# Optimization experiments

Hardware: AMD Instinct MI355X
Metric: run time of the kernel (lower is better)

The kernel has to match this reference:

```python
import math
import jax
import jax.numpy as jnp
from jax import lax


D_MODEL = 1024
BATCH = 4
SEQ = 4096
DEPTH = 4

GRID_W = 64
CTX_LEN = 256
QBLOCK = 128

DIFF_HEADS = 4
DIFF_QK_DIM = 64
DIFF_V_DIM = 2 * DIFF_QK_DIM
DIFF_WIDTH = DIFF_HEADS * DIFF_V_DIM

S5_WIDTH = 512
S5_GROUP = 16
S5_GROUPS = S5_WIDTH // S5_GROUP
S5_STATE = 64

WIN_Q_HEADS = 8
WIN_KV_HEADS = 2
WIN_HEAD_DIM = 64
WIN_GROUP = WIN_Q_HEADS // WIN_KV_HEADS
WIN_WIDTH = WIN_Q_HEADS * WIN_HEAD_DIM
WINDOW = 128

ROPE_DIM = 64
N_BRANCHES = 3
D_FF = 4 * D_MODEL
ROPE_BASE = 10000.0
EPS = 1e-6
NEG_INF = -1e30

IN_WIDTHS = (2 * DIFF_HEADS * DIFF_QK_DIM, 2 * DIFF_HEADS * DIFF_QK_DIM, DIFF_WIDTH, S5_WIDTH,
             WIN_WIDTH, WIN_KV_HEADS * WIN_HEAD_DIM, WIN_KV_HEADS * WIN_HEAD_DIM, N_BRANCHES * D_MODEL)
D_IN = sum(IN_WIDTHS)


def _in_offsets():
    offs, acc = [], 0
    for w in IN_WIDTHS[:-1]:
        acc += w
        offs.append(acc)
    return offs


def rms_norm(x, g):
    xf = x.astype(jnp.float32)
    y = xf * lax.rsqrt(jnp.mean(jnp.square(xf), -1, keepdims=True) + EPS)
    return (y * g.astype(jnp.float32)).astype(x.dtype)


def axial_rope(rows, head_dim):
    n_freq = head_dim // 4
    inv = ROPE_BASE ** (-jnp.arange(n_freq, dtype=jnp.float32) / n_freq)
    r = jnp.repeat(jnp.arange(rows, dtype=jnp.float32), GRID_W)
    col = jnp.tile(jnp.arange(GRID_W, dtype=jnp.float32), rows)
    ang = jnp.concatenate([r[:, None] * inv, col[:, None] * inv], -1)
    return jnp.cos(ang), jnp.sin(ang)


def apply_rope(x, cos, sin):
    bshape = (1, x.shape[1]) + (1,) * (x.ndim - 3) + (cos.shape[-1],)
    cos = cos.reshape(bshape)
    sin = sin.reshape(bshape)
    x1, x2 = jnp.split(x.astype(jnp.float32), 2, -1)
    return jnp.concatenate([x1 * cos - x2 * sin, x2 * cos + x1 * sin], -1).astype(x.dtype)


def diff_attention(q_lat, k_lat, v_lat, q_ctx, k_ctx, v_ctx, cos, sin, q_g, k_g, lam, lam_init, out_g, need_ctx):
    b, n, _ = q_lat.shape
    nc = q_ctx.shape[1]
    sh = (2, DIFF_HEADS, DIFF_QK_DIM)
    scale = DIFF_QK_DIM ** -0.5
    ql = apply_rope(rms_norm(q_lat.reshape((b, n) + sh), q_g), cos, sin)
    kl = apply_rope(rms_norm(k_lat.reshape((b, n) + sh), k_g), cos, sin)
    kc = rms_norm(k_ctx.reshape((b, nc) + sh), k_g)
    vl = v_lat.reshape(b, n, DIFF_HEADS, DIFF_V_DIM)
    vc = v_ctx.reshape(b, nc, DIFF_HEADS, DIFF_V_DIM)
    k_all = jnp.concatenate([kc, kl], 1)
    v_all = jnp.concatenate([vc, vl], 1)

    def attend(q, k, v):
        s = jnp.einsum('bqmhd,bkmhd->bmhqk', q, k).astype(jnp.float32) * scale
        p = jax.nn.softmax(s, -1)
        p = p[:, 0] - lam * p[:, 1]
        return jnp.einsum('bhqk,bkhe->bqhe', p.astype(v.dtype), v)

    def post(o, length):
        o = rms_norm(o, out_g) * (1.0 - lam_init)
        return o.reshape(b, length, DIFF_WIDTH)

    nb = n // QBLOCK
    q_blocks = ql.reshape((b, nb, QBLOCK) + sh).swapaxes(0, 1)
    o = lax.map(lambda qb: attend(qb, k_all, v_all), q_blocks)
    y_lat = post(o.swapaxes(0, 1).reshape(b, n, DIFF_HEADS, DIFF_V_DIM), n)
    y_ctx = None
    if need_ctx:
        qc = rms_norm(q_ctx.reshape((b, nc) + sh), q_g)
        y_ctx = post(attend(qc, kc, vc), nc)
    return y_lat, y_ctx


def window_gqa(q_lat, k_lat, v_lat, q_ctx, k_ctx, v_ctx, cos, sin, q_g, k_g, sink, need_ctx):
    b, n, _ = q_lat.shape
    nc = q_ctx.shape[1]
    scale = WIN_HEAD_DIM ** -0.5
    ql = apply_rope(rms_norm(q_lat.reshape(b, n, WIN_KV_HEADS, WIN_GROUP, WIN_HEAD_DIM), q_g), cos, sin)
    kl = apply_rope(rms_norm(k_lat.reshape(b, n, WIN_KV_HEADS, WIN_HEAD_DIM), k_g), cos, sin)
    vl = v_lat.reshape(b, n, WIN_KV_HEADS, WIN_HEAD_DIM)
    kc = rms_norm(k_ctx.reshape(b, nc, WIN_KV_HEADS, WIN_HEAD_DIM), k_g)
    vc = v_ctx.reshape(b, nc, WIN_KV_HEADS, WIN_HEAD_DIM)
    sink_l = sink.astype(jnp.float32).reshape(WIN_KV_HEADS, WIN_GROUP)

    nb = n // QBLOCK
    qb = ql.reshape(b, nb, QBLOCK, WIN_KV_HEADS, WIN_GROUP, WIN_HEAD_DIM)
    pad = ((0, 0), (QBLOCK, QBLOCK), (0, 0), (0, 0))
    kp = jnp.pad(kl, pad).reshape(b, nb + 2, QBLOCK, WIN_KV_HEADS, WIN_HEAD_DIM)
    vp = jnp.pad(vl, pad).reshape(b, nb + 2, QBLOCK, WIN_KV_HEADS, WIN_HEAD_DIM)
    k_band = jnp.concatenate([kp[:, :-2], kp[:, 1:-1], kp[:, 2:]], 2)
    v_band = jnp.concatenate([vp[:, :-2], vp[:, 1:-1], vp[:, 2:]], 2)
    qi = jnp.arange(QBLOCK)
    sj = jnp.arange(3 * QBLOCK)
    key_pos = jnp.arange(nb)[:, None] * QBLOCK - QBLOCK + sj[None, :]
    rel = sj[None, :] - QBLOCK - qi[:, None]
    valid = (jnp.abs(rel) <= WINDOW)[None] & ((key_pos >= 0) & (key_pos < n))[:, None, :]

    s_band = jnp.einsum('bnqkgd,bnskd->bnkgqs', qb, k_band).astype(jnp.float32) * scale
    s_band = jnp.where(valid[None, :, None, None], s_band, NEG_INF)
    s_ctx = jnp.einsum('bnqkgd,bskd->bnkgqs', qb, kc).astype(jnp.float32) * scale
    s_sink = jnp.broadcast_to(sink_l[None, None, :, :, None, None], s_ctx.shape[:-1] + (1,))
    p = jax.nn.softmax(jnp.concatenate([s_ctx, s_band, s_sink], -1), -1).astype(vl.dtype)
    o = (jnp.einsum('bnkgqs,bskd->bnqkgd', p[..., :nc], vc)
         + jnp.einsum('bnkgqs,bnskd->bnqkgd', p[..., nc:nc + 3 * QBLOCK], v_band))
    y_lat = o.reshape(b, n, WIN_WIDTH)
    y_ctx = None
    if need_ctx:
        qc = rms_norm(q_ctx.reshape(b, nc, WIN_KV_HEADS, WIN_GROUP, WIN_HEAD_DIM), q_g)
        s = jnp.einsum('bqkgd,bskd->bkgqs', qc, kc).astype(jnp.float32) * scale
        s_sk = jnp.broadcast_to(sink_l[None, :, :, None, None], s.shape[:-1] + (1,))
        pc = jax.nn.softmax(jnp.concatenate([s, s_sk], -1), -1).astype(vc.dtype)
        y_ctx = jnp.einsum('bkgqs,bskd->bqkgd', pc[..., :nc], vc).reshape(b, nc, WIN_WIDTH)
    return y_lat, y_ctx


def s5_discretize(lam_re, lam_im, log_dt, b_re, b_im):
    dt = jnp.exp(log_dt)[:, None]
    mag = jnp.exp(lam_re * dt)
    ang = lam_im * dt
    a_re = mag * jnp.cos(ang)
    a_im = mag * jnp.sin(ang)
    den = jnp.square(lam_re) + jnp.square(lam_im)
    n_re = a_re - 1.0
    f_re = (n_re * lam_re + a_im * lam_im) / den
    f_im = (a_im * lam_re - n_re * lam_im) / den
    bb_re = f_re[..., None] * b_re - f_im[..., None] * b_im
    bb_im = f_re[..., None] * b_im + f_im[..., None] * b_re
    return a_re, a_im, bb_re, bb_im


def _ssm_combine(left, right):
    a1r, a1i, b1r, b1i = left
    a2r, a2i, b2r, b2i = right
    return (a2r * a1r - a2i * a1i, a2r * a1i + a2i * a1r,
            a2r * b1r - a2i * b1i + b2r, a2r * b1i + a2i * b1r + b2i)


def s5_scan(a_re, a_im, bu_re, bu_im, reverse, init=None):
    if init is not None:
        idx = bu_re.shape[1] - 1 if reverse else 0
        s_re, s_im = init
        bu_re = bu_re.at[:, idx].add(a_re * s_re - a_im * s_im)
        bu_im = bu_im.at[:, idx].add(a_re * s_im + a_im * s_re)
    ar = jnp.broadcast_to(a_re, bu_re.shape)
    ai = jnp.broadcast_to(a_im, bu_re.shape)
    _, _, s_re, s_im = lax.associative_scan(_ssm_combine, (ar, ai, bu_re, bu_im), reverse=reverse, axis=1)
    return s_re, s_im


def s5_readout(c_re, c_im, s_re, s_im):
    y = jnp.einsum('ghp,blgp->blgh', c_re, s_re) - jnp.einsum('ghp,blgp->blgh', c_im, s_im)
    return y.reshape(y.shape[0], y.shape[1], S5_WIDTH)


def s5_mixer(u_lat, u_ctx, lam_re, lam_im, log_dt, b_re, b_im, c_re, c_im, d_skip, w_glu, need_ctx):
    f32 = jnp.float32
    b, n, _ = u_lat.shape
    nc = u_ctx.shape[1]
    ul = u_lat.astype(f32).reshape(b, n, S5_GROUPS, S5_GROUP)
    uc = u_ctx.astype(f32).reshape(b, nc, S5_GROUPS, S5_GROUP)
    dsk = d_skip.astype(f32)
    y_lat = u_lat.astype(f32) * dsk
    y_ctx = u_ctx.astype(f32) * dsk if need_ctx else None
    for direction, reverse in ((0, False), (1, True)):
        a_re, a_im, bb_re, bb_im = s5_discretize(lam_re[direction].astype(f32), lam_im[direction].astype(f32),
                                                 log_dt[direction].astype(f32), b_re[direction].astype(f32),
                                                 b_im[direction].astype(f32))
        cr = c_re[direction].astype(f32)
        ci = c_im[direction].astype(f32)
        cs_re, cs_im = s5_scan(a_re, a_im, jnp.einsum('gph,blgh->blgp', bb_re, uc),
                               jnp.einsum('gph,blgh->blgp', bb_im, uc), reverse)
        edge = 0 if reverse else nc - 1
        ls_re, ls_im = s5_scan(a_re, a_im, jnp.einsum('gph,blgh->blgp', bb_re, ul),
                               jnp.einsum('gph,blgh->blgp', bb_im, ul), reverse,
                               init=(cs_re[:, edge], cs_im[:, edge]))
        y_lat = y_lat + s5_readout(cr, ci, ls_re, ls_im)
        if need_ctx:
            y_ctx = y_ctx + s5_readout(cr, ci, cs_re, cs_im)

    def glu(y):
        g = jax.nn.gelu(y.astype(u_lat.dtype))
        return g * jax.nn.sigmoid(g @ w_glu)

    return glu(y_lat), (glu(y_ctx) if need_ctx else None)


def setup_inputs(seed: int = 0) -> dict:
    key = jax.random.key(seed)
    ks = iter(jax.random.split(key, 48))
    f32 = jnp.float32

    def nrm(shape, scale):
        return jax.random.normal(next(ks), shape, f32) * scale

    def gain(shape):
        return 1.0 + nrm(shape, 0.02)

    L, D = DEPTH, D_MODEL
    G, P, HG = S5_GROUPS, S5_STATE, S5_GROUP
    n_idx = jnp.arange(P, dtype=f32)
    return {
        'x': nrm((BATCH, SEQ, D), 1.0),
        'c': nrm((BATCH, D), 1.0),
        'ctx': nrm((BATCH, CTX_LEN, D), 1.0),
        'c_ctx': nrm((D,), 1.0),
        'w_mod': nrm((L, D, 6 * D), 0.5 * D ** -0.5),
        'b_mod': nrm((L, 6 * D), 0.02),
        'norm1_g': gain((L, D)),
        'norm2_g': gain((L, D)),
        'w_in': nrm((L, D, D_IN), D ** -0.5),
        'diff_q_norm_g': gain((L, DIFF_QK_DIM)),
# ... rest of the reference not shown
```

## Files before the change

kernel.hip:

```cpp
#include <hip/hip_runtime.h>
#include <hip/hip_cooperative_groups.h>
#include <cstdio>
#include <cstdint>
namespace cg = cooperative_groups;

typedef unsigned short bf16_t;
typedef short bf16x8 __attribute__((ext_vector_type(8)));
typedef short bf16x4 __attribute__((ext_vector_type(4)));
typedef float f32x4 __attribute__((ext_vector_type(4)));
typedef float f32x2 __attribute__((ext_vector_type(2)));
typedef unsigned u32x4 __attribute__((ext_vector_type(4)));
typedef unsigned u32x2 __attribute__((ext_vector_type(2)));
typedef __bf16 bf2_t __attribute__((ext_vector_type(2)));

#define DI __device__ __forceinline__
#define MFMA16(a, b, c) __builtin_amdgcn_mfma_f32_16x16x32_bf16((a), (b), (c), 0, 0, 0)

constexpr int D = 1024, NB = 4, SEQ = 4096, DEPTH = 4, CTX = 256, POS = CTX + SEQ  ;
constexpr int NLAT = NB * SEQ  , NCTX = NB * CTX  , NTOK = NLAT + NCTX  ;
constexpr int DIN = 5888, DFF = 4096;
constexpr float EPS = 1e-6f;
constexpr float LOG2E = 1.4426950408889634f;
constexpr int NCH = POS / 32;

constexpr size_t SZ_W_IN = (size_t)DIN * D * 2, SZ_W_GLU = 512 * 512 * 2, SZ_W_P = 1024 * 512 * 2, SZ_W_OUT = (size_t)D * D * 2, SZ_W_FF = (size_t)D * DFF * 2;
constexpr size_t OFF_W_IN = 0;
constexpr size_t OFF_W_GLU = OFF_W_IN + SZ_W_IN;
constexpr size_t OFF_W_PD = OFF_W_GLU + SZ_W_GLU;
constexpr size_t OFF_W_PS = OFF_W_PD + SZ_W_P;
constexpr size_t OFF_W_PW = OFF_W_PS + SZ_W_P;
constexpr size_t OFF_W_OUT = OFF_W_PW + SZ_W_P;
constexpr size_t OFF_W_FF1 = OFF_W_OUT + SZ_W_OUT;
constexpr size_t OFF_W_FF2 = OFF_W_FF1 + SZ_W_FF;
constexpr size_t OFF_MODV = OFF_W_FF2 + SZ_W_FF;
constexpr size_t OFF_ROPE = OFF_MODV + (size_t)DEPTH * 5 * 6144 * 4;
constexpr size_t OFF_LAM = OFF_ROPE + 8192;
constexpr size_t OFF_H = OFF_LAM + 256;
constexpr size_t OFF_ABUF = OFF_H + (size_t)NTOK * D * 4;
constexpr size_t OFF_R1 = OFF_ABUF + (size_t)NTOK * D * 2;
constexpr size_t SZ_HEADBUF = (size_t)NB * 8 * POS * 64 * 2;
constexpr size_t OFF_QD = OFF_R1;
constexpr size_t OFF_KD = OFF_QD + SZ_HEADBUF;
constexpr size_t OFF_VDT = OFF_KD + SZ_HEADBUF;
constexpr size_t OFF_SU = OFF_VDT + SZ_HEADBUF;
constexpr size_t OFF_QW = OFF_SU + (size_t)NTOK * 512 * 2;
constexpr size_t OFF_KW = OFF_QW + SZ_HEADBUF;
constexpr size_t OFF_VWT = OFF_KW + SZ_HEADBUF / 4;
constexpr size_t OFF_GATES = OFF_VWT + SZ_HEADBUF / 4;
constexpr size_t OFF_YD = OFF_GATES + (size_t)NTOK * 3072 * 2;
constexpr size_t OFF_YS = OFF_YD + (size_t)NTOK * 512 * 2;
constexpr size_t OFF_YW = OFF_YS + (size_t)NTOK * 512 * 2;
constexpr size_t OFF_GB = OFF_YW + (size_t)NTOK * 512 * 2;
constexpr size_t OFF_EB = OFF_GB + (size_t)NTOK * 512 * 2;
constexpr size_t OFF_END = OFF_EB + (size_t)NB * 32 * 2 * (NCH + 8) * 64 * 8;
constexpr size_t OFF_BAR = OFF_END;
constexpr size_t BAR_BYTES = 16384;
constexpr size_t WS_NEED = OFF_BAR + BAR_BYTES;
constexpr size_t OFF_M = OFF_QD;
constexpr size_t OFF_U = OFF_R1;
static_assert((size_t)NTOK * DFF * 2 <= OFF_END - OFF_R1, "u alias");

struct Params {
  const float *x, *c, *ctx, *c_ctx, *w_mod, *b_mod, *norm1_g, *norm2_g, *w_in;
  const float *dq_g, *dk_g, *lq1, *lk1, *lq2, *lk2, *dout_g;
  const float *s5_lre, *s5_lim, *s5_ldt, *s5_bre, *s5_bim, *s5_cre, *s5_cim, *s5_d, *s5_wglu;
  const float *wq_g, *wk_g, *w_sink;
  const float *w_pd, *w_ps, *w_pw, *w_out, *w_ff1, *w_ff2;
  float* out;
  unsigned char* ws;
};

DI int get_tid() { int t = threadIdx.x; asm volatile("" : "+v"(t)); return t; }
DI int get_bid() { int b = blockIdx.x; asm volatile("" : "+s"(b)); return b; }
DI unsigned pack2(float lo, float hi) { f32x2 v = {lo, hi}; bf2_t r = __builtin_convertvector(v, bf2_t); return __builtin_bit_cast(unsigned, r); }
DI float sigmoidf_(float x) { return __builtin_amdgcn_rcpf(1.0f + __expf(-x)); }
DI float gelu_tanh(float x) { const float z = 0.7978845608028654f * (x + 0.044715f * x * x * x); const float e = __expf(2.0f * z); const float t = 1.0f - 2.0f * __builtin_amdgcn_rcpf(e + 1.0f); return 0.5f * x * (1.0f + t); }
DI f32x4 ld_bf4(const bf16_t* p_) { const u32x2 r = *(const u32x2*)p_; f32x4 v; v[0] = __uint_as_float(r[0] << 16); v[1] = __uint_as_float(r[0] & 0xffff0000u); v[2] = __uint_as_float(r[1] << 16); v[3] = __uint_as_float(r[1] & 0xffff0000u); return v; }
DI float xshfl(float v, int m) { return __shfl_xor(v, m, 64); }

constexpr int SMEM_BYTES = 65552;
constexpr int LDT = 72;

DI u32x4 gload_async(const void* ptr) { u32x4 r; asm volatile("global_load_dwordx4 %0, %1, off" : "=v"(r) : "v"(ptr) : "memory"); return r; }
DI u32x4 gload_async_s(const void* sbase, unsigned voff) { u32x4 r; asm volatile("global_load_dwordx4 %0, %1, %2" : "=v"(r) : "v"(voff), "s"(sbase) : "memory"); return r; }
#define VM_WAIT8(N, R, Q) asm volatile("s_waitcnt vmcnt(" #N ")" : "+v"(R[0]), "+v"(R[1]), "+v"(R[2]), "+v"(R[3]), "+v"(Q[0]), "+v"(Q[1]), "+v"(Q[2]), "+v"(Q[3]) :: "memory")
template <bool PERM = false, bool SWAP = false>
DI void gemm_mainloop(f32x4 (&acc)[4][4], const bf16_t* __restrict__ A, int lda, const bf16_t* __restrict__ B, int ldb, int K, bf16_t* As, bf16_t* Bs) {
  const int tid = get_tid(), lane = tid & 63, wid = tid >> 6, wr = wid >> 1, wc = wid & 1, lr = lane & 15, lg = lane >> 4;
  const int crow = tid >> 3, ckc = (tid & 7) * 8;
  constexpr int TB = 128 * 64;
  const int swc = (((tid & 7) ^ (crow & 7)) * 8);
  const int swcB = PERM ? (((tid & 7) ^ ((((crow >> 3) & 3) * 2 + ((crow & 7) >> 1)) & 7)) * 8) : swc;
  u32x4 ra0[4], rb0[4], ra1[4], rb1[4];
  unsigned aoff[4], boff[4];
#pragma unroll
  for (int i = 0; i < 4; ++i) { aoff[i] = (unsigned)(((crow + i * 32) * lda + ckc) * 2); boff[i] = (unsigned)(((crow + i * 32) * ldb + ckc) * 2); }
#define GM_LOAD(RA, RB, KOFF) do { const char* ab_ = (const char*)A + (size_t)(KOFF) * 2; const char* bb_ = (const char*)B + (size_t)(KOFF) * 2; \
    _Pragma("unroll") for (int i = 0; i < 4; ++i) { RA[i] = gload_async_s(ab_, aoff[i]); RB[i] = gload_async_s(bb_, boff[i]); } } while (0)
#define GM_STORE(RA, RB, BUF) do { _Pragma("unroll") for (int i = 0; i < 4; ++i) { *(u32x4*)(As + (BUF) * 2 * TB + (crow + i * 32) * 64 + swc) = RA[i]; *(u32x4*)(As + (BUF) * 2 * TB + TB + (crow + i * 32) * 64 + swcB) = RB[i]; } } while (0)
#define GM_COMPUTE(BUF) do { const bf16_t* as_ = As + (BUF) * 2 * TB; const bf16_t* bs_ = as_ + TB; \
    bf16x8 af[2][4], bfr[2][4];     \
    _Pragma("unroll") for (int ks = 0; ks < 2; ++ks) { const int co_ = ((ks * 4 + lg) ^ (lr & 7)) * 8; \
      _Pragma("unroll") for (int mi = 0; mi < 4; ++mi) af[ks][mi] = *(const bf16x8*)(as_ + (wr * 64 + mi * 16 + lr) * 64 + co_); \
      _Pragma("unroll") for (int ni = 0; ni < 4; ++ni) { \
        if (PERM) { const int rw_ = (ni & 1) * 4 + (lr & 3); const int key_ = ((lr >> 2) * 2 + (rw_ >> 1)) & 7; bfr[ks][ni] = *(const bf16x8*)(bs_ + (wc * 64 + (ni >> 1) * 32 + (lr >> 2) * 8 + rw_) * 64 + (((ks * 4 + lg) ^ key_) * 8)); } \
        else bfr[ks][ni] = *(const bf16x8*)(bs_ + (wc * 64 + ni * 16 + lr) * 64 + co_); } } \
    __builtin_amdgcn_sched_barrier(0); \
    __builtin_amdgcn_s_setprio(1); \
    _Pragma("unroll") for (int ks = 0; ks < 2; ++ks) _Pragma("unroll") for (int mi = 0; mi < 4; ++mi) _Pragma("unroll") for (int ni = 0; ni < 4; ++ni) acc[mi][ni] = SWAP ? MFMA16(af[ks][mi], bfr[ks][ni], acc[mi][ni]) : MFMA16(bfr[ks][ni], af[ks][mi], acc[mi][ni]); \
    __builtin_amdgcn_s_setprio(0); \
    __builtin_amdgcn_sched_barrier(0); } while (0)
  asm volatile("s_waitcnt vmcnt(0)" ::: "memory");
  GM_LOAD(ra0, rb0, 0); GM_LOAD(ra1, rb1, 64);
  __syncthreads();
  VM_WAIT8(8, ra0, rb0); GM_STORE(ra0, rb0, 0); GM_LOAD(ra0, rb0, (128 < K ? 128 : 0));
  __syncthreads();
  for (int k0 = 0; k0 < K; k0 += 128) {
    const int kn1 = k0 + 192 < K ? k0 + 192 : 0, kn0 = k0 + 256 < K ? k0 + 256 : 0;
    VM_WAIT8(8, ra1, rb1); GM_STORE(ra1, rb1, 1); GM_LOAD(ra1, rb1, kn1);
    GM_COMPUTE(0); __syncthreads();
    VM_WAIT8(8, ra0, rb0); GM_STORE(ra0, rb0, 0); GM_LOAD(ra0, rb0, kn0);
    GM_COMPUTE(1); __syncthreads();
  }
  VM_WAIT8(0, ra0, rb0); VM_WAIT8(0, ra1, rb1);
#undef GM_LOAD
#undef GM_STORE
#undef GM_COMPUTE
}
DI void zero_acc(f32x4 (&acc)[4][4]) {
#pragma unroll
  for (int mi = 0; mi < 4; ++mi)
#pragma unroll
    for (int ni = 0; ni < 4; ++ni) acc[mi][ni] = (f32x4){0.f, 0.f, 0.f, 0.f};
}

DI void convert_tile(const float* __restrict__ src, int K, int N, bf16_t* __restrict__ dst, int kt, int nt, float* tile) {
  const int tid = get_tid();
  { const int r = tid >> 4, c4 = (tid & 15) * 4;
#pragma unroll
    for (int i = 0; i < 4; ++i) { const int k = r + i * 16; const f32x4 v = *(const f32x4*)(src + (size_t)(kt * 64 + k) * N + nt * 64 + c4);
      tile[k * 65 + c4 + 0] = v[0]; tile[k * 65 + c4 + 1] = v[1]; tile[k * 65 + c4 + 2] = v[2]; tile[k * 65 + c4 + 3] = v[3]; } }
  __syncthreads();
  { const int n = tid >> 2, kc = (tid & 3) * 16; u32x4 o0, o1;
#pragma unroll
    for (int q = 0; q < 4; ++q) { o0[q] = pack2(tile[(kc + 2 * q) * 65 + n], tile[(kc + 2 * q + 1) * 65 + n]); o1[q] = pack2(tile[(kc + 8 + 2 * q) * 65 + n], tile[(kc + 8 + 2 * q + 1) * 65 + n]); }
    bf16_t* d = dst + (size_t)(nt * 64 + n) * K + kt * 64 + kc; *(u32x4*)d = o0; *(u32x4*)(d + 8) = o1; }
  __syncthreads();
}
DI void convert_item(const Params& p, int l, int t, float* tile) {
  unsigned char* ws = p.ws;
  const float* src; bf16_t* dst; int K, N, idx;
  if (t < 1472) { idx = t; src = p.w_in + (size_t)l * D * DIN; K = D; N = DIN; dst = (bf16_t*)(ws + OFF_W_IN); }
  else if (t < 1536) { idx = t - 1472; src = p.s5_wglu + (size_t)l * 512 * 512; K = 512; N = 512; dst = (bf16_t*)(ws + OFF_W_GLU); }
  else if (t < 1664) { idx = t - 1536; src = p.w_pd + (size_t)l * 512 * D; K = 512; N = D; dst = (bf16_t*)(ws + OFF_W_PD); }
  else if (t < 1792) { idx = t - 1664; src = p.w_ps + (size_t)l * 512 * D; K = 512; N = D; dst = (bf16_t*)(ws + OFF_W_PS); }
  else if (t < 1920) { idx = t - 1792; src = p.w_pw + (size_t)l * 512 * D; K = 512; N = D; dst = (bf16_t*)(ws + OFF_W_PW); }
  else if (t < 2176) { idx = t - 1920; src = p.w_out + (size_t)l * D * D; K = D; N = D; dst = (bf16_t*)(ws + OFF_W_OUT); }
  else if (t < 3200) { idx = t - 2176; src = p.w_ff1 + (size_t)l * D * DFF; K = D; N = DFF; dst = (bf16_t*)(ws + OFF_W_FF1); }
  else { idx = t - 3200; src = p.w_ff2 + (size_t)l * DFF * D; K = DFF; N = D; dst = (bf16_t*)(ws + OFF_W_FF2); }
  const int nts = N / 64; convert_tile(src, K, N, dst, idx / nts, idx % nts, tile);
}
constexpr int CONV_EARLY = 3200, CONV_ALL = 4224;
DI void convert_layer(const Params& p, int l, int t_begin, unsigned char* smem) {
  float* tile = (float*)smem;
  for (int t = t_begin + get_bid(); t < CONV_ALL; t += gridDim.x) convert_item(p, l, t, tile);
}
DI void convert_steal(const Params& p, int l, unsigned char* smem) {
  float* tile = (float*)smem;
  volatile int* smw = (volatile int*)(smem + SMEM_BYTES - 16);
  unsigned* ctr = (unsigned*)(p.ws + OFF_LAM) + 48 + l;
  for (;;) {
    __syncthreads();
    if (get_tid() == 0) *smw = (int)atomicAdd(ctr, 1u);
    __syncthreads();
    int t = *smw; t = __builtin_amdgcn_readfirstlane(t);
    if (t >= CONV_EARLY) break;
    convert_item(p, l, t, tile);
  }
}

DI void phase0_misc(const Params& p, unsigned char* smem) {
  unsigned char* ws = p.ws;
  const int tid = get_tid();
  if (get_bid() == 0) {
    float* rope = (float*)(ws + OFF_ROPE);
    for (int i = tid; i < 1024; i += 256) { const int pos = i >> 4, f = i & 15; const float inv = powf(10000.0f, -(float)f / 16.0f); const float ang = (float)pos * inv; rope[i] = cosf(ang); rope[1024 + i] = sinf(ang); }
    if (tid < DEPTH) { const int l = tid; float s1 = 0.f, s2 = 0.f;
      for (int i = 0; i < 64; ++i) { s1 += p.lq1[l * 64 + i] * p.lk1[l * 64 + i]; s2 += p.lq2[l * 64 + i] * p.lk2[l * 64 + i]; }
      const float lam_init = 0.8f - 0.6f * expf(-0.3f * (float)l);
      ((float*)(ws + OFF_LAM))[l] = expf(s1) - expf(s2) + lam_init; }
    if (tid >= 64 && tid < 64 + DEPTH) { const int l = tid - 64; float a = 0.f, b2 = 0.f, c2 = 0.f, d2 = 0.f;
      for (int i = 0; i < 64; ++i) { a = fmaxf(a, fabsf(p.dq_g[l * 64 + i])); b2 = fmaxf(b2, fabsf(p.dk_g[l * 64 + i])); c2 = fmaxf(c2, fabsf(p.wq_g[l * 64 + i])); d2 = fmaxf(d2, fabsf(p.wk_g[l * 64 + i])); }
      ((float*)(ws + OFF_LAM))[4 + l] = 8.0f * LOG2E * 1.02f * a * b2;
      ((float*)(ws + OFF_LAM))[8 + l] = 8.0f * LOG2E * 1.02f * c2 * d2;
      for (int i = 0; i < 8; ++i) ((unsigned*)(ws + OFF_LAM))[16 + l * 8 + i] = 0u;
      ((unsigned*)(ws + OFF_LAM))[48 + l] = 0u; }
  }
  float* sc = (float*)smem;
  float* red = sc + 5 * 1024;
  for (int i = tid; i < 5 * 1024; i += 256) { const int bb = i >> 10, k = i & 1023; const float v = bb < 4 ? p.c[bb * 1024 + k] : p.c_ctx[k]; sc[i] = v / (1.0f + __expf(-v)); }
  __syncthreads();
  float* modv = (float*)(ws + OFF_MODV);
  for (int t = get_bid(); t < DEPTH * 96; t += gridDim.x) {
    const int l = t / 96, cb = t % 96, kq = tid >> 6, cl = tid & 63, col = cb * 64 + cl;
    const float* w = p.w_mod + (size_t)l * D * 6144 + col;
    float s[5] = {0.f, 0.f, 0.f, 0.f, 0.f};
    for (int k = kq * 256; k < kq * 256 + 256; ++k) { const float wv = w[(size_t)k * 6144];
#pragma unroll
      for (int bb = 0; bb < 5; ++bb) s[bb] += sc[bb * 1024 + k] * wv; }
#pragma unroll
    for (int bb = 0; bb < 5; ++bb) red[(kq * 5 + bb) * 64 + cl] = s[bb];
    __syncthreads();
    for (int i = tid; i < 5 * 64; i += 256) { const int bb = i >> 6, c2 = i & 63; const float v = red[(0 * 5 + bb) * 64 + c2] + red[(1 * 5 + bb) * 64 + c2] + red[(2 * 5 + bb) * 64 + c2] + red[(3 * 5 + bb) * 64 + c2];
      modv[((size_t)l * 5 + bb) * 6144 + cb * 64 + c2] = v + p.b_mod[l * 6144 + cb * 64 + c2]; }
    __syncthreads();
  }
}

DI void norm_phase(const Params& p, int l, const float* gvec, int sh_off, int sc_off, int nrows, bool first = false) {
  const int tid = get_tid(), lane = tid & 63, wid = tid >> 6;
  const float* h = (const float*)(p.ws + OFF_H); bf16_t* out = (bf16_t*)(p.ws + OFF_ABUF);
  const float* modv = (const float*)(p.ws + OFF_MODV) + (size_t)l * 5 * 6144;
  constexpr int RPW = 4;
  for (int t = get_bid(); t < nrows / (4 * RPW); t += gridDim.x) {
    const int row0 = t * (4 * RPW) + wid * RPW;
    const int bb = row0 < NLAT ? row0 / SEQ : 4;
    const float* mv = modv + bb * 6144;
    f32x4 v[RPW][4];
#pragma unroll
    for (int r = 0; r < RPW; ++r) { const int row = row0 + r;
      const float* hr = first ? (row < NLAT ? p.x + (size_t)row * D : p.ctx + (size_t)(row - NLAT) * D) : h + (size_t)row * D;
#pragma unroll
      for (int it = 0; it < 4; ++it) v[r][it] = *(const f32x4*)(hr + it * 256 + lane * 4); }
    f32x4 gm[4], s0[4];
#pragma unroll
    for (int it = 0; it < 4; ++it) { const int idx = it * 256 + lane * 4;
      const f32x4 g = *(const f32x4*)(gvec + idx), s1 = *(const f32x4*)(mv + sc_off + idx); s0[it] = *(const f32x4*)(mv + sh_off + idx);
      gm[it] = g * (1.0f + s1); }
    float ss[RPW];
#pragma unroll
    for (int r = 0; r < RPW; ++r) { float a = 0.f;
#pragma unroll
      for (int it = 0; it < 4; ++it) a += v[r][it][0] * v[r][it][0] + v[r][it][1] * v[r][it][1] + v[r][it][2] * v[r][it][2] + v[r][it][3] * v[r][it][3];
      ss[r] = a; }
#pragma unroll
    for (int m = 1; m < 64; m <<= 1)
#pragma unroll
      for (int r = 0; r < RPW; ++r) ss[r] += xshfl(ss[r], m);
#pragma unroll
    for (int r = 0; r < RPW; ++r) { const float rstd = rsqrtf(ss[r] * (1.0f / 1024.0f) + EPS);
#pragma unroll
      for (int it = 0; it < 4; ++it) { const int idx = it * 256 + lane * 4;
        const f32x4 y = v[r][it] * rstd * gm[it] + s0[it];
        u32x2 o; o[0] = pack2(y[0], y[1]); o[1] = pack2(y[2], y[3]); *(u32x2*)(out + (size_t)(row0 + r) * D + idx) = o; } }
  }
}

DI void inproj_epilogue(const Params& p, int l, const f32x4 (&acc)[4][4], int m0, int n0) {
  unsigned char* ws = p.ws;
  const int tid = get_tid(), lane = tid & 63, wid = tid >> 6, wr = wid >> 1, wc = wid & 1, lr = lane & 15, lg = lane >> 4;
  const bool is_lat = m0 < NLAT;
  int b, i0; if (is_lat) { b = m0 / SEQ; i0 = m0 % SEQ; } else { const int c0 = m0 - NLAT; b = c0 / CTX; i0 = c0 % CTX; }
  const int pos0 = is_lat ? CTX + i0 : i0;
  const int hc = n0 + wc * 64;
  int seg;
  if (n0 < 512) seg = 0; else if (n0 < 1024) seg = 1; else if (n0 < 1536) seg = 2; else if (n0 < 2048) seg = 3; else if (n0 < 2560) seg = 4; else if (n0 < 2688) seg = 5; else if (n0 < 2816) seg = 6; else seg = 7;
  if (seg == 0 || seg == 1 || seg == 4 || seg == 5) {
    const float* gv; bf16_t* dst; float qs = 1.0f;
    if (seg == 0) { const int c = hc; gv = p.dq_g + l * 64; dst = (bf16_t*)(ws + OFF_QD) + ((size_t)((b * 2 + c / 256) * 4 + (c % 256) / 64) * POS) * 64; qs = 0.125f * LOG2E; }
    else if (seg == 1) { const int c = hc - 512; gv = p.dk_g + l * 64; dst = (bf16_t*)(ws + OFF_KD) + ((size_t)((b * 2 + c / 256) * 4 + (c % 256) / 64) * POS) * 64; }
    else if (seg == 4) { const int c = hc - 2048; gv = p.wq_g + l * 64; dst = (bf16_t*)(ws + OFF_QW) + ((size_t)(b * 8 + c / 64) * POS) * 64; qs = 0.125f * LOG2E; }
    else { const int c = hc - 2560; gv = p.wk_g + l * 64; dst = (bf16_t*)(ws + OFF_KW) + ((size_t)(b * 2 + c / 64) * POS) * 64; }
    const float* rope = (const float*)(ws + OFF_ROPE);
    f32x4 gq[4];
#pragma unroll
    for (int ni = 0; ni < 4; ++ni) gq[ni] = *(const f32x4*)(gv + ni * 16 + lg * 4);
#pragma unroll
    for (int mi = 0; mi < 4; ++mi) {
      const int r = wr * 64 + mi * 16 + lr;
      float ss = 0.f;
#pragma unroll
      for (int ni = 0; ni < 4; ++ni)
#pragma unroll
        for (int j = 0; j < 4; ++j) ss += acc[mi][ni][j] * acc[mi][ni][j];
      ss += xshfl(ss, 16); ss += xshfl(ss, 32);
      const float rstd = rsqrtf(ss * (1.0f / 64.0f) + EPS);
// ... 380 lines not shown
      u32x4 w; w[0] = pack2(sg * v0[0], sg * v0[1]); w[1] = pack2(sg * v0[2], sg * v0[3]); w[2] = pack2(sg * v1[0], sg * v1[1]); w[3] = pack2(sg * v1[2], sg * v1[3]);
      Cf[d][ks] = __builtin_bit_cast(bf16x8, w);
    }
    float pr = are[d], pi_ = aim[d];
#pragma unroll
    for (int q = 0; q < 5; ++q) { const float nr = pr * pr - pi_ * pi_, ni = 2.0f * pr * pi_; pr = nr; pi_ = ni; }
    a32r[d] = pr; a32i[d] = pi_;
    float rr = 1.f, ri = 0.f, br_ = pr, bi_ = pi_;
#pragma unroll
    for (int bit = 0; bit < 7; ++bit) { if ((CR >> bit) & 1) { const float nr = rr * br_ - ri * bi_, ni = rr * bi_ + ri * br_; rr = nr; ri = ni; } const float nr = br_ * br_ - bi_ * bi_, ni = 2.0f * br_ * bi_; br_ = nr; bi_ = ni; }
    aCRr[d] = rr; aCRi[d] = ri;
  }
  const f32x4 dsk = *(const f32x4*)(p.s5_d + l * 512 + g * 16 + lg * 4);
  bf16_t* gb = (bf16_t*)(ws + OFF_GB);
  for (int k = wid; k < NCH; k += NW) {
    f32x4 acc[2] = {{0.f, 0.f, 0.f, 0.f}, {0.f, 0.f, 0.f, 0.f}};
    u32x4 uq[2]; uq[0] = s5_load_uf(sug, k, 0, lr, lg); uq[1] = s5_load_uf(sug, k, 1, lr, lg);
    u32x2 us[2]; us[0] = *(const u32x2*)(sug + (size_t)(k * 32 + lr) * 16 + lg * 4); us[1] = *(const u32x2*)(sug + (size_t)(k * 32 + 16 + lr) * 16 + lg * 4);
    float s0[2][2];
#pragma unroll
    for (int d = 0; d < 2; ++d) { const float* e_ = Eb + ((size_t)(d * (NCH + 8) + s5_cmap(d, k)) * 64 + lane) * 2;
      s0[d][0] = __hip_atomic_load(e_, __ATOMIC_RELAXED, __HIP_MEMORY_SCOPE_AGENT); s0[d][1] = __hip_atomic_load(e_ + 1, __ATOMIC_RELAXED, __HIP_MEMORY_SCOPE_AGENT); }
#pragma unroll
    for (int d = 0; d < 2; ++d) {
      const int c = s5_cmap(d, k), r = c / CR, j = c - r * CR;
      const float* Ed = Eb + (size_t)d * (NCH + 8) * 128 + lane * 2;
      float tr = 0.f, ti = 0.f;
#pragma unroll
      for (int r2 = 0; r2 < NR - 1; ++r2) if (r2 < r) {
        const float er = __hip_atomic_load(Ed + (size_t)(NCH + r2) * 128, __ATOMIC_RELAXED, __HIP_MEMORY_SCOPE_AGENT), ei = __hip_atomic_load(Ed + (size_t)(NCH + r2) * 128 + 1, __ATOMIC_RELAXED, __HIP_MEMORY_SCOPE_AGENT);
        const float nr = aCRr[d] * tr - aCRi[d] * ti + er, ni = aCRr[d] * ti + aCRi[d] * tr + ei; tr = nr; ti = ni; }
      float pr = 1.f, pi_ = 0.f, br_ = a32r[d], bi_ = a32i[d];
      for (int bit = 0; bit < 7; ++bit) { if ((j >> bit) & 1) { const float nr = pr * br_ - pi_ * bi_, ni = pr * bi_ + pi_ * br_; pr = nr; pi_ = ni; } const float nr = br_ * br_ - bi_ * bi_, ni = 2.0f * br_ * bi_; br_ = nr; bi_ = ni; }
      float sr = s0[d][0] + (pr * tr - pi_ * ti), si = s0[d][1] + (pr * ti + pi_ * tr);
#pragma unroll
      for (int hh = 0; hh < 2; ++hh) {
        const int tt = d ? 1 - hh : hh;
        __builtin_amdgcn_wave_barrier();
        s5_bu_tile(uq[tt], Bf[d], Bsm, lr, lg);
        __builtin_amdgcn_wave_barrier();
        if (d) S5_SCAN(1, are[1], aim[1], true); else S5_SCAN(0, are[0], aim[0], true);
        __builtin_amdgcn_wave_barrier();
#pragma unroll
        for (int ks = 0; ks < 4; ++ks) { const bf16x8 sf = *(const bf16x8*)(Ssm + lr * SST + ks * 32 + lg * 8); acc[tt] = MFMA16(Cf[d][ks], sf, acc[tt]); }
      }
    }
#pragma unroll
    for (int tt = 0; tt < 2; ++tt) { const int row = s5_row(b, k, tt * 16 + lr);
      f32x4 u; u[0] = __uint_as_float(us[tt][0] << 16); u[1] = __uint_as_float(us[tt][0] & 0xffff0000u); u[2] = __uint_as_float(us[tt][1] << 16); u[3] = __uint_as_float(us[tt][1] & 0xffff0000u);
      float y[4];
#pragma unroll
      for (int j = 0; j < 4; ++j) y[j] = gelu_tanh(acc[tt][j] + u[j] * dsk[j]);
      u32x2 o; o[0] = pack2(y[0], y[1]); o[1] = pack2(y[2], y[3]); *(u32x2*)(gb + (size_t)row * 512 + g * 16 + lg * 4) = o; }
  }
}

DI void mixer_phase(const Params& p, int l, unsigned char* smem) {
  const bool need_ctx = l < DEPTH - 1;
  volatile int* smw = (volatile int*)(smem + SMEM_BYTES - 16);
  constexpr int QL = SEQ / QU, QC = CTX / QU, QLD = SEQ / QUD, QCD = CTX / QUD;
  const int n_s5 = 16, n_dl = 2 * QLD, n_dc = need_ctx ? 2 * QCD : 0, n_wl = 4 * QL, n_wc = need_ctx ? 4 * QC : 0;
  const int total = n_dl + n_s5 + n_dc + n_wl + n_wc;
  const int x0 = get_bid() & 7;
  for (int dx = 0; dx < 8; ++dx) {
    const int xq = (x0 + dx) & 7;
    unsigned* ctr = (unsigned*)(p.ws + OFF_LAM) + 16 + l * 8 + xq;
    for (;;) {
      __syncthreads();
      if (get_tid() == 0) *smw = (int)atomicAdd(ctr, 1u);
      __syncthreads();
      int u = *smw;
      u = __builtin_amdgcn_readfirstlane(u);
      if (u >= total) break;
      int type, bq, hd, qi; bool is_lat = true;
      if (u < n_s5) { const int idx = xq * 16 + u; type = 1; bq = idx >> 5; hd = idx & 31; qi = 0; }
      else if ((u -= n_s5) < n_dl) { const int gidx = xq + 8 * (u / QLD); type = 0; bq = gidx >> 2; hd = gidx & 3; qi = u % QLD; }
      else if ((u -= n_dl) < n_dc) { const int gidx = xq + 8 * (u / QCD); type = 0; is_lat = false; bq = gidx >> 2; hd = gidx & 3; qi = u % QCD; }
      else if ((u -= n_dc) < n_wl) { type = 2; bq = xq >> 1; hd = (xq & 1) * 4 + (u & 3); qi = u >> 2; }
      else { u -= n_wl; type = 2; is_lat = false; bq = xq >> 1; hd = (xq & 1) * 4 + (u & 3); qi = u >> 2; }
      if (type == 0) diff_unit(p, l, bq, hd, is_lat, qi, smem);
      else if (type == 1) s5_unit(p, l, bq, hd, smem);
      else win_unit(p, l, bq, hd, is_lat, qi, smem);
    }
  }
}

#define EPI_LOOP_BEGIN { const int tid_ = get_tid(), lane_ = tid_ & 63, wid_ = tid_ >> 6, wr_ = wid_ >> 1, wc_ = wid_ & 1, lr_ = lane_ & 15, lg_ = lane_ >> 4; \
  _Pragma("unroll") for (int mi = 0; mi < 4; ++mi) { const int row = m0 + wr_ * 64 + mi * 16 + lr_; \
  _Pragma("unroll") for (int ni = 0; ni < 4; ++ni) { const int col = n0 + wc_ * 64 + ni * 16 + lg_ * 4;
#define EPI_LOOP_END } } }

DI void glu_phase(const Params& p, int MT, unsigned char* smem) {
  bf16_t* As = (bf16_t*)smem; bf16_t* Bs = As + 128 * LDT;
  const bf16_t* G = (const bf16_t*)(p.ws + OFF_GB); const bf16_t* W = (const bf16_t*)(p.ws + OFF_W_GLU); bf16_t* ys = (bf16_t*)(p.ws + OFF_YS);
  constexpr int NT = 4;
  for (int t = get_bid(); t < MT * NT; t += gridDim.x) {
    const int m0 = (t / NT) * 128, n0 = (t % NT) * 128;
    f32x4 acc[4][4]; zero_acc(acc);
    gemm_mainloop(acc, G + (size_t)m0 * 512, 512, W + (size_t)n0 * 512, 512, 512, As, Bs);
    EPI_LOOP_BEGIN
      const u32x2 gr = *(const u32x2*)(G + (size_t)row * 512 + col);
      const float g0 = __uint_as_float(gr[0] << 16), g1 = __uint_as_float(gr[0] & 0xffff0000u), g2 = __uint_as_float(gr[1] << 16), g3 = __uint_as_float(gr[1] & 0xffff0000u);
      u32x2 o; o[0] = pack2(g0 * sigmoidf_(acc[mi][ni][0]), g1 * sigmoidf_(acc[mi][ni][1])); o[1] = pack2(g2 * sigmoidf_(acc[mi][ni][2]), g3 * sigmoidf_(acc[mi][ni][3]));
      *(u32x2*)(ys + (size_t)row * 512 + col) = o;
    EPI_LOOP_END
  }
}
DI void merge_phase(const Params& p, int MT, unsigned char* smem) {
  bf16_t* As = (bf16_t*)smem; bf16_t* Bs = As + 128 * LDT;
  const bf16_t* gt = (const bf16_t*)(p.ws + OFF_GATES); bf16_t* mo = (bf16_t*)(p.ws + OFF_M);
  constexpr int NT = 8;
  for (int t = get_bid(); t < MT * NT; t += gridDim.x) {
    const int m0 = (t / NT) * 128, n0 = (t % NT) * 128;
    f32x4 acc[4][4]; zero_acc(acc);
#pragma unroll 1
    for (int br = 0; br < 3; ++br) {
      const bf16_t* Y = (const bf16_t*)(p.ws + (br == 0 ? OFF_YD : br == 1 ? OFF_YS : OFF_YW));
      const bf16_t* W = (const bf16_t*)(p.ws + (br == 0 ? OFF_W_PD : br == 1 ? OFF_W_PS : OFF_W_PW));
      gemm_mainloop(acc, Y + (size_t)m0 * 512, 512, W + (size_t)n0 * 512, 512, 512, As, Bs);
      if (br < 2) {
        EPI_LOOP_BEGIN
          const f32x4 g0 = ld_bf4(gt + (size_t)row * 3072 + br * 1024 + col), g1 = ld_bf4(gt + (size_t)row * 3072 + (br + 1) * 1024 + col);
#pragma unroll
          for (int j = 0; j < 4; ++j) acc[mi][ni][j] *= fmaxf(g0[j], 1e-30f) * __builtin_amdgcn_rcpf(fmaxf(g1[j], 1e-30f));
        EPI_LOOP_END
      } else {
        EPI_LOOP_BEGIN
          const f32x4 g2 = ld_bf4(gt + (size_t)row * 3072 + 2048 + col);
          u32x2 o; o[0] = pack2(acc[mi][ni][0] * fmaxf(g2[0], 1e-30f), acc[mi][ni][1] * fmaxf(g2[1], 1e-30f)); o[1] = pack2(acc[mi][ni][2] * fmaxf(g2[2], 1e-30f), acc[mi][ni][3] * fmaxf(g2[3], 1e-30f));
          *(u32x2*)(mo + (size_t)row * D + col) = o;
        EPI_LOOP_END
      }
    }
  }
}
DI void resid_phase(const Params& p, int l, const bf16_t* A, int K, const bf16_t* W, int gate_off, float* dst, int MT, unsigned char* smem, bool first = false) {
  bf16_t* As = (bf16_t*)smem; bf16_t* Bs = As + 128 * LDT;
  const float* h = (const float*)(p.ws + OFF_H);
  const float* modv = (const float*)(p.ws + OFF_MODV) + (size_t)l * 5 * 6144;
  constexpr int NT = 8;
  for (int t = get_bid(); t < MT * NT; t += gridDim.x) {
    const int m0 = (t / NT) * 128, n0 = (t % NT) * 128;
    f32x4 acc[4][4]; zero_acc(acc);
    gemm_mainloop(acc, A + (size_t)m0 * K, K, W + (size_t)n0 * K, K, K, As, Bs);
    const int bb = m0 < NLAT ? m0 / SEQ : 4;
    EPI_LOOP_BEGIN
      const f32x4 gv = *(const f32x4*)(modv + bb * 6144 + gate_off + col);
      const f32x4 hv = *(const f32x4*)((first ? (row < NLAT ? p.x + (size_t)row * D : p.ctx + (size_t)(row - NLAT) * D) : h + (size_t)row * D) + col);
      *(f32x4*)(dst + (size_t)row * D + col) = hv + gv * acc[mi][ni];
    EPI_LOOP_END
  }
}
DI void ff1_phase(const Params& p, int MT, unsigned char* smem) {
  bf16_t* As = (bf16_t*)smem; bf16_t* Bs = As + 128 * LDT;
  const bf16_t* A = (const bf16_t*)(p.ws + OFF_ABUF); const bf16_t* W = (const bf16_t*)(p.ws + OFF_W_FF1); bf16_t* uo = (bf16_t*)(p.ws + OFF_U);
  constexpr int NT = DFF / 128;
  for (int t = get_bid(); t < MT * NT; t += gridDim.x) {
    const int m0 = (t / NT) * 128, n0 = (t % NT) * 128;
    f32x4 acc[4][4]; zero_acc(acc);
    gemm_mainloop<true>(acc, A + (size_t)m0 * D, D, W + (size_t)n0 * D, D, D, As, Bs);
    const int tid_ = get_tid(), lane_ = tid_ & 63, wid_ = tid_ >> 6, wr_ = wid_ >> 1, wc_ = wid_ & 1, lr_ = lane_ & 15, lg_ = lane_ >> 4;
#pragma unroll
    for (int mi = 0; mi < 4; ++mi) { const int row = m0 + wr_ * 64 + mi * 16 + lr_;
#pragma unroll
      for (int q = 0; q < 2; ++q) { const int col = n0 + wc_ * 64 + q * 32 + lg_ * 8;
        float r[8];
#pragma unroll
        for (int j = 0; j < 4; ++j) { const float v0 = fmaxf(acc[mi][2 * q][j], 0.f), v1 = fmaxf(acc[mi][2 * q + 1][j], 0.f); r[j] = v0 * v0; r[4 + j] = v1 * v1; }
        u32x4 o; o[0] = pack2(r[0], r[1]); o[1] = pack2(r[2], r[3]); o[2] = pack2(r[4], r[5]); o[3] = pack2(r[6], r[7]);
        *(u32x4*)(uo + (size_t)row * DFF + col) = o; } }
  }
}

#define XB_TMO      128
#define XB_XCNT(j)  (256  + 64 * (j))
#define XB_XSUB(j)  (1280 + 64 * (j))
#define XB_XGEN(j)  (2304 + 64 * (j))
#define XB_TOP      3328
#define XB_TOPGEN   3392
#define XCD_BAR_WORDS 3456
#define XB_SPIN_CAP (1u << 18)
#define XLAS __attribute__((address_space(3)))

__device__ __forceinline__ unsigned xb_ld(unsigned* p)              { return __hip_atomic_load(p, __ATOMIC_RELAXED, __HIP_MEMORY_SCOPE_AGENT); }
__device__ __forceinline__ unsigned xb_add(unsigned* p, unsigned v) { return __hip_atomic_fetch_add(p, v, __ATOMIC_RELAXED, __HIP_MEMORY_SCOPE_AGENT); }
__device__ __forceinline__ unsigned xb_xcc_id() { return (unsigned)__builtin_amdgcn_s_getreg((3 << 11) | 20) & 0xFu; }
#define XB_SPIN(cond, bar) do { unsigned _sp = 0; while (cond) { __builtin_amdgcn_s_sleep(1); \
    if ((++_sp & 255u) == 0u) { if (xb_ld(&(bar)[XB_TMO])) break; if (_sp > XB_SPIN_CAP) { atomicAdd(&(bar)[XB_TMO], 1u); break; } } } } while (0)

struct XcdBarrier {
    unsigned* bar; unsigned x;
    volatile XLAS unsigned* st;
};

__device__ __forceinline__ XcdBarrier xcd_barrier_post(unsigned* bar, volatile XLAS unsigned* st) {
    XcdBarrier b; b.bar = bar; b.x = xb_xcc_id(); b.st = st;
    if (threadIdx.x == 0) (void)xb_add(&bar[XB_XCNT(b.x)], 1u);
    return b;
}
__device__ __forceinline__ void xcd_barrier_complete(unsigned* bar, unsigned x, unsigned& nloc, unsigned& nx) {
    const unsigned G = gridDim.x * gridDim.y * gridDim.z;
    unsigned sum, cnt, mine, sp = 0u;
    for (;;) {
        sum = 0u; cnt = 0u; mine = 0u;
#pragma unroll
        for (unsigned j = 0; j < 16; ++j) { const unsigned c = xb_ld(&bar[XB_XCNT(j)]); sum += c; cnt += (c > 0u) ? 1u : 0u; mine = (j == x) ? c : mine; }
        if (sum == G) break;
        __builtin_amdgcn_s_sleep(1);
        if ((++sp & 255u) == 0u) { if (xb_ld(&bar[XB_TMO])) break; if (sp > XB_SPIN_CAP) { atomicAdd(&bar[XB_TMO], 1u); break; } }
    }
    nloc = mine > 0u ? mine : 1u; nx = cnt > 0u ? cnt : 1u;
}

__device__ __forceinline__ void xcd_barrier(const XcdBarrier& b) {
    asm volatile("s_waitcnt vmcnt(0)" ::: "memory");
    __syncthreads();
    if (threadIdx.x == 0) {
        unsigned* bar = b.bar;
        __builtin_amdgcn_s_waitcnt(0);
        unsigned nloc = b.st[0], nx = b.st[1];
        if (nloc == 0u) { xcd_barrier_complete(bar, b.x, nloc, nx); b.st[0] = nloc; b.st[1] = nx; }
        const unsigned old = xb_add(&bar[XB_XSUB(b.x)], 1u);
        const unsigned gen = old / nloc;
        if (old + 1u == (gen + 1u) * nloc) {
            __builtin_amdgcn_fence(__ATOMIC_RELEASE, "agent");
            asm volatile("s_waitcnt vmcnt(0)" ::: "memory");
            const unsigned og = xb_add(&bar[XB_TOP], 1u);
            const unsigned tg = og / nx;
            if (og + 1u == (tg + 1u) * nx) xb_add(&bar[XB_TOPGEN], 1u);
            else XB_SPIN(xb_ld(&bar[XB_TOPGEN]) == tg, bar);
            __builtin_amdgcn_fence(__ATOMIC_ACQUIRE, "agent");
            xb_add(&bar[XB_XGEN(b.x)], 1u);
            asm volatile("s_waitcnt vmcnt(0)" ::: "memory");
        } else {
            XB_SPIN(xb_ld(&bar[XB_XGEN(b.x)]) == gen, bar);
            __builtin_amdgcn_fence(__ATOMIC_ACQUIRE, "agent");
            asm volatile("s_waitcnt vmcnt(0)" ::: "memory");
        }
    }
    __syncthreads();
}


__global__ void __launch_bounds__(256, 2) fwd_megakernel(Params p) {
  __shared__ __attribute__((aligned(16))) unsigned char smem[SMEM_BYTES];
  __shared__ uint4 xb_words;
  cg::grid_group grid = cg::this_grid();
  unsigned char* ws = p.ws;
  if (threadIdx.x == 0) xb_words = make_uint4(0u, 0u, 0u, 0u);
  __syncthreads();
  const XcdBarrier xb = xcd_barrier_post((unsigned*)(ws + OFF_BAR), (volatile XLAS unsigned*)&xb_words);
  phase0_misc(p, smem);
  __syncthreads();
  convert_layer(p, 0, 0, smem);
  if (p.ws == nullptr) grid.sync();
  for (int l = 0; l < DEPTH; ++l) {
    const bool need_ctx = l < DEPTH - 1;
    const int MT = need_ctx ? NTOK / 128 : NLAT / 128;
    xcd_barrier(xb);
    if (l > 0) convert_layer(p, l, CONV_EARLY, smem);
    norm_phase(p, l, p.norm1_g + l * D, 0, 1024, NTOK, l == 0);
    xcd_barrier(xb);
    inproj_phase(p, l, smem);
    xcd_barrier(xb);
    mixer_phase(p, l, smem);
    xcd_barrier(xb);
    glu_phase(p, MT, smem);
    xcd_barrier(xb);
    merge_phase(p, MT, smem);
    xcd_barrier(xb);
    resid_phase(p, l, (const bf16_t*)(ws + OFF_M), D, (const bf16_t*)(ws + OFF_W_OUT), 2048, (float*)(ws + OFF_H), MT, smem, l == 0);
    xcd_barrier(xb);
    norm_phase(p, l, p.norm2_g + l * D, 3072, 4096, MT * 128);
    xcd_barrier(xb);
    ff1_phase(p, MT, smem);
    xcd_barrier(xb);
    resid_phase(p, l, (const bf16_t*)(ws + OFF_U), DFF, (const bf16_t*)(ws + OFF_W_FF2), 5120, need_ctx ? (float*)(ws + OFF_H) : p.out, MT, smem);
    if (need_ctx) convert_steal(p, l + 1, smem);
  }
}

extern "C" void kernel_launch(void* const* d_in, const int* in_sizes, int n_in, void* d_out, int out_size, void* d_ws, size_t ws_size, hipStream_t stream) {
  static int grid_blocks = 0;
  if (!grid_blocks) {
    int dev = 0, cus = 0, per_cu = 0;
    (void)hipGetDevice(&dev);
    (void)hipDeviceGetAttribute(&cus, hipDeviceAttributeMultiprocessorCount, dev);
    (void)hipOccupancyMaxActiveBlocksPerMultiprocessor(&per_cu, fwd_megakernel, 256, 0);
    if (per_cu > 2) per_cu = 2;
    if (per_cu < 1) per_cu = 1;
    grid_blocks = cus * per_cu;
  }
  if (ws_size < WS_NEED) { fprintf(stderr, "workspace too small: %zu < %zu\n", ws_size, (size_t)WS_NEED); return; }
  (void)hipMemsetAsync((unsigned char*)d_ws + OFF_BAR, 0, BAR_BYTES, stream);
  Params p{};
  const float* const* in = (const float* const*)d_in;
  p.x = in[0]; p.c = in[1]; p.ctx = in[2]; p.c_ctx = in[3]; p.w_mod = in[4]; p.b_mod = in[5]; p.norm1_g = in[6]; p.norm2_g = in[7]; p.w_in = in[8];
  p.dq_g = in[9]; p.dk_g = in[10]; p.lq1 = in[11]; p.lk1 = in[12]; p.lq2 = in[13]; p.lk2 = in[14]; p.dout_g = in[15];
  p.s5_lre = in[16]; p.s5_lim = in[17]; p.s5_ldt = in[18]; p.s5_bre = in[19]; p.s5_bim = in[20]; p.s5_cre = in[21]; p.s5_cim = in[22]; p.s5_d = in[23]; p.s5_wglu = in[24];
  p.wq_g = in[25]; p.wk_g = in[26]; p.w_sink = in[27];
  p.w_pd = in[28]; p.w_ps = in[29]; p.w_pw = in[30]; p.w_out = in[31]; p.w_ff1 = in[32]; p.w_ff2 = in[33];
  p.out = (float*)d_out; p.ws = (unsigned char*)d_ws;
  void* args[] = {&p};
  hipError_t e = hipLaunchCooperativeKernel((void*)fwd_megakernel, dim3(grid_blocks), dim3(256), args, 0, stream);
  if (e != hipSuccess) fprintf(stderr, "cooperative launch failed: %s (grid %d)\n", hipGetErrorString(e), grid_blocks);
}
```

Before: 6.412 ms.

## Stream FF1 GEMM tiles through a continuous cross-tile prefetch pipeline

Adds a gemm_stream routine that treats all output tiles assigned to a block as one continuous sequence of K-steps, so global loads for the next tile are issued while the current tile finishes and the pipeline is not drained and refilled per tile. The FF1 phase now uses it, running the squared-ReLU epilogue through a lambda at each tile boundary. This targets the pipeline warm-up and drain stalls between tiles, at the cost of higher register pressure and an epilogue that now sits inside the load pipeline. The K-step counter test assumes KT is a power of two.

```diff
diff --git a/kernel.hip b/kernel.hip
--- a/kernel.hip
+++ b/kernel.hip
@@ -132,6 +132,58 @@
   for (int mi = 0; mi < 4; ++mi)
 #pragma unroll
     for (int ni = 0; ni < 4; ++ni) acc[mi][ni] = (f32x4){0.f, 0.f, 0.f, 0.f};
+}
+
+template <int KC, bool PERM, class Epi>
+DI void gemm_stream(const bf16_t* __restrict__ A, const bf16_t* __restrict__ W, int ntiles, int NT, bf16_t* As, const Epi& epi) {
+  const int G = gridDim.x, bid = get_bid();
+  if (bid >= ntiles) return;
+  constexpr int KT = KC / 64;
+  const int T = (ntiles - bid + G - 1) / G, total = T * KT;
+  const int tid = get_tid(), lane = tid & 63, wid = tid >> 6, wr = wid >> 1, wc = wid & 1, lr = lane & 15, lg = lane >> 4;
+  const int crow = tid >> 3, ckc = (tid & 7) * 8;
+  constexpr int TB = 128 * 64;
+  const int swc = (((tid & 7) ^ (crow & 7)) * 8);
+  const int swcB = PERM ? (((tid & 7) ^ ((((crow >> 3) & 3) * 2 + ((crow & 7) >> 1)) & 7)) * 8) : swc;
+  unsigned aoff[4];
+#pragma unroll
+  for (int i = 0; i < 4; ++i) aoff[i] = (unsigned)(((crow + i * 32) * KC + ckc) * 2);
+  u32x4 ra0[4], rb0[4], ra1[4], rb1[4];
+  bf16x8 af[2][4], bfr[2][4];
+  f32x4 acc[4][4]; zero_acc(acc);
+#define GS_LOAD(RA, RB, I) do { int i_ = (I); int ti_ = i_ / KT; const int ko_ = (i_ - ti_ * KT) * 64; ti_ = ti_ < T ? ti_ : T - 1; const int t_ = bid + ti_ * G; const int mt_ = t_ / NT, nt_ = t_ - mt_ * NT; \
+    const char* ab_ = (const char*)(A + (size_t)mt_ * 128 * KC + ko_); const char* bb_ = (const char*)(W + (size_t)nt_ * 128 * KC + ko_); \
+    _Pragma("unroll") for (int i = 0; i < 4; ++i) { RA[i] = gload_async_s(ab_, aoff[i]); RB[i] = gload_async_s(bb_, aoff[i]); } } while (0)
+#define GS_STORE(RA, RB, BUF) do { _Pragma("unroll") for (int i = 0; i < 4; ++i) { *(u32x4*)(As + (BUF) * 2 * TB + (crow + i * 32) * 64 + swc) = RA[i]; *(u32x4*)(As + (BUF) * 2 * TB + TB + (crow + i * 32) * 64 + swcB) = RB[i]; } } while (0)
+#define GS_COMPUTE(BUF) do { const bf16_t* as_ = As + (BUF) * 2 * TB; const bf16_t* bs_ = as_ + TB; \
+    _Pragma("unroll") for (int ks = 0; ks < 2; ++ks) { const int co_ = ((ks * 4 + lg) ^ (lr & 7)) * 8; \
+      _Pragma("unroll") for (int mi = 0; mi < 4; ++mi) af[ks][mi] = *(const bf16x8*)(as_ + (wr * 64 + mi * 16 + lr) * 64 + co_); \
+      _Pragma("unroll") for (int ni = 0; ni < 4; ++ni) { \
+        if (PERM) { const int rw_ = (ni & 1) * 4 + (lr & 3); const int key_ = ((lr >> 2) * 2 + (rw_ >> 1)) & 7; bfr[ks][ni] = *(const bf16x8*)(bs_ + (wc * 64 + (ni >> 1) * 32 + (lr >> 2) * 8 + rw_) * 64 + (((ks * 4 + lg) ^ key_) * 8)); } \
+        else bfr[ks][ni] = *(const bf16x8*)(bs_ + (wc * 64 + ni * 16 + lr) * 64 + co_); } } \
+    __builtin_amdgcn_sched_barrier(0); __builtin_amdgcn_s_setprio(1); \
+    _Pragma("unroll") for (int ks = 0; ks < 2; ++ks) _Pragma("unroll") for (int mi = 0; mi < 4; ++mi) _Pragma("unroll") for (int ni = 0; ni < 4; ++ni) acc[mi][ni] = MFMA16(bfr[ks][ni], af[ks][mi], acc[mi][ni]); \
+    __builtin_amdgcn_s_setprio(0); __builtin_amdgcn_sched_barrier(0); } while (0)
+  asm volatile("s_waitcnt vmcnt(0)" ::: "memory");
+  GS_LOAD(ra0, rb0, 0); GS_LOAD(ra1, rb1, 1);
+  __syncthreads();
+  VM_WAIT8(8, ra0, rb0); GS_STORE(ra0, rb0, 0); GS_LOAD(ra0, rb0, 2);
+  __syncthreads();
+  for (int sidx = 0; sidx < total; sidx += 2) {
+    VM_WAIT8(8, ra1, rb1); GS_STORE(ra1, rb1, 1); GS_LOAD(ra1, rb1, sidx + 3);
+    GS_COMPUTE(0); __syncthreads();
+    VM_WAIT8(8, ra0, rb0); GS_STORE(ra0, rb0, 0); GS_LOAD(ra0, rb0, sidx + 4);
+    GS_COMPUTE(1); __syncthreads();
+    if (((sidx + 2) & (KT - 1)) == 0) {
+      const int t_ = bid + (sidx / KT) * G; const int mt_ = t_ / NT, nt_ = t_ - mt_ * NT;
+      epi(acc, mt_ * 128, nt_ * 128);
+      zero_acc(acc);
+    }
+  }
+  VM_WAIT8(0, ra0, rb0); VM_WAIT8(0, ra1, rb1);
+#undef GS_LOAD
+#undef GS_STORE
+#undef GS_COMPUTE
 }
 
 DI void convert_tile(const float* __restrict__ src, int K, int N, bf16_t* __restrict__ dst, int kt, int nt, float* tile) {
@@ -818,13 +870,9 @@
   }
 }
 DI void ff1_phase(const Params& p, int MT, unsigned char* smem) {
-  bf16_t* As = (bf16_t*)smem; bf16_t* Bs = As + 128 * LDT;
   const bf16_t* A = (const bf16_t*)(p.ws + OFF_ABUF); const bf16_t* W = (const bf16_t*)(p.ws + OFF_W_FF1); bf16_t* uo = (bf16_t*)(p.ws + OFF_U);
   constexpr int NT = DFF / 128;
-  for (int t = get_bid(); t < MT * NT; t += gridDim.x) {
-    const int m0 = (t / NT) * 128, n0 = (t % NT) * 128;
-    f32x4 acc[4][4]; zero_acc(acc);
-    gemm_mainloop<true>(acc, A + (size_t)m0 * D, D, W + (size_t)n0 * D, D, D, As, Bs);
+  gemm_stream<D, true>(A, W, MT * NT, NT, (bf16_t*)smem, [&](const f32x4 (&acc)[4][4], int m0, int n0) {
     const int tid_ = get_tid(), lane_ = tid_ & 63, wid_ = tid_ >> 6, wr_ = wid_ >> 1, wc_ = wid_ & 1, lr_ = lane_ & 15, lg_ = lane_ >> 4;
 #pragma unroll
     for (int mi = 0; mi < 4; ++mi) { const int row = m0 + wr_ * 64 + mi * 16 + lr_;
@@ -835,7 +883,7 @@
         for (int j = 0; j < 4; ++j) { const float v0 = fmaxf(acc[mi][2 * q][j], 0.f), v1 = fmaxf(acc[mi][2 * q + 1][j], 0.f); r[j] = v0 * v0; r[4 + j] = v1 * v1; }
         u32x4 o; o[0] = pack2(r[0], r[1]); o[1] = pack2(r[2], r[3]); o[2] = pack2(r[4], r[5]); o[3] = pack2(r[6], r[7]);
         *(u32x4*)(uo + (size_t)row * DFF + col) = o; } }
-  }
+  });
 }
 
 #define XB_TMO      128
```

Measured after the change: 6.344 ms. About the same (-1.1%).
